# Kernel tuning notes

Measured on AMD Instinct MI355X. Metric: run time of the kernel, lower is better.

## Reference

```python
"""Two-layer interleaved hybrid streaming-encoder trunk.

Layer 0: pre-RMSNorm -> chunk-causal differential attention (QK-norm, partial rotary),
         SiLU-gated branch -> output projection -> residual add.
Layer 1: pre-RMSNorm -> forgetting attention (FoX; QK-norm, cumulative log-forget-gate bias,
         per-frame causal, no rotary), SiLU-gated branch -> output projection -> residual add.
Layer i uses mixer (i mod 2). Parameters are stacked over the layers that use each mixer.

Inputs:  x (BATCH, SEQ, D_MODEL) float32, positions (BATCH, SEQ) int32 (absolute stream positions)
Output:  (BATCH, SEQ, D_MODEL)
"""
import math
import jax, jax.numpy as jnp
from jax import lax

D_MODEL = 2048
BATCH = 8
SEQ = 2048
DEPTH = 2

CHUNK = 64
Q_BLOCK = 128
N_MIXERS = 2
ROPE_THETA = 500000.0
ROT_FRACTION = 4
EPS = 1e-6
BRANCH_WIDTH = D_MODEL

DIFF_HEAD_DIM = 128
DIFF_HEADS = BRANCH_WIDTH // (2 * DIFF_HEAD_DIM)
FOX_HEAD_DIM = 128
FOX_HEADS = BRANCH_WIDTH // FOX_HEAD_DIM

N_LAYERS_A = (DEPTH + 1) // 2
N_LAYERS_B = DEPTH // 2


def rms_norm(x, gain):
    xf = x.astype(jnp.float32)
    y = xf * lax.rsqrt(jnp.mean(xf * xf, axis=-1, keepdims=True) + EPS)
    return (y * gain.astype(jnp.float32)).astype(x.dtype)


def partial_rope(x, positions):
    rot = x.shape[-1] // ROT_FRACTION
    half = rot // 2
    inv_freq = ROPE_THETA ** (-jnp.arange(half, dtype=jnp.float32) / half)
    ang = positions.astype(jnp.float32)[:, :, None, None] * inv_freq
    cos, sin = jnp.cos(ang), jnp.sin(ang)
    xr = x[..., :rot].astype(jnp.float32)
    x1, x2 = xr[..., :half], xr[..., half:]
    xr = jnp.concatenate([x1 * cos - x2 * sin, x2 * cos + x1 * sin], axis=-1)
    return jnp.concatenate([xr.astype(x.dtype), x[..., rot:]], axis=-1)


def chunk_causal_diff_attention(q1, q2, k1, k2, v, lam):
    S = q1.shape[1]
    scale = q1.shape[-1] ** -0.5
    outs = []
    for start in range(0, S, Q_BLOCK):
        end = start + Q_BLOCK
        mask = (jnp.arange(end) // CHUNK)[None, :] <= (jnp.arange(start, end) // CHUNK)[:, None]

        def attn_map(q, k):
            s = jnp.einsum("bqhd,bkhd->bhqk", q[:, start:end].astype(jnp.float32),
                           k[:, :end].astype(jnp.float32)) * scale
            return jax.nn.softmax(jnp.where(mask, s, -jnp.inf), axis=-1)

        p = attn_map(q1, k1) - lam * attn_map(q2, k2)
        outs.append(jnp.einsum("bhqk,bkhe->bqhe", p.astype(v.dtype), v[:, :end]))
    return jnp.concatenate(outs, axis=1)


def forgetting_attention(q, k, v, log_f):
    S = q.shape[1]
    scale = q.shape[-1] ** -0.5
    cum = jnp.transpose(jnp.cumsum(log_f, axis=1), (0, 2, 1))
    outs = []
    for start in range(0, S, Q_BLOCK):
        end = start + Q_BLOCK
        mask = jnp.arange(end)[None, :] <= jnp.arange(start, end)[:, None]
        s = jnp.einsum("bqhd,bkhd->bhqk", q[:, start:end].astype(jnp.float32),
                       k[:, :end].astype(jnp.float32)) * scale
        s = s + (cum[:, :, start:end, None] - cum[:, :, None, :end])
        p = jax.nn.softmax(jnp.where(mask, s, -jnp.inf), axis=-1)
        outs.append(jnp.einsum("bhqk,bkhd->bqhd", p.astype(v.dtype), v[:, :end]))
    return jnp.concatenate(outs, axis=1)


def diff_attn_layer(x, positions, norm_g, w_in, q_norm_g, k_norm_g,
                    lq1, lk1, lq2, lk2, sub_norm_g, w_out, layer_idx):
    B, S, _ = x.shape
    lambda_init = 0.8 - 0.6 * math.exp(-0.3 * layer_idx)
    h = rms_norm(x, norm_g)
    q, k, v, gate = jnp.split(h @ w_in, 4, axis=-1)
    q = partial_rope(rms_norm(q.reshape(B, S, 2 * DIFF_HEADS, DIFF_HEAD_DIM), q_norm_g), positions)
    k = partial_rope(rms_norm(k.reshape(B, S, 2 * DIFF_HEADS, DIFF_HEAD_DIM), k_norm_g), positions)
    q = q.reshape(B, S, DIFF_HEADS, 2, DIFF_HEAD_DIM)
    k = k.reshape(B, S, DIFF_HEADS, 2, DIFF_HEAD_DIM)
    v = v.reshape(B, S, DIFF_HEADS, 2 * DIFF_HEAD_DIM)
    lam = (jnp.exp(jnp.sum(lq1.astype(jnp.float32) * lk1.astype(jnp.float32)))
           - jnp.exp(jnp.sum(lq2.astype(jnp.float32) * lk2.astype(jnp.float32)))
           + lambda_init)
    o = chunk_causal_diff_attention(q[:, :, :, 0], q[:, :, :, 1], k[:, :, :, 0], k[:, :, :, 1], v, lam)
    o = rms_norm(o, sub_norm_g) * (1.0 - lambda_init)
    o = o.reshape(B, S, BRANCH_WIDTH) * jax.nn.silu(gate)
    return x + o @ w_out


def forgetting_attn_layer(x, norm_g, w_in, f_bias, q_norm_g, k_norm_g, w_out):
    B, S, _ = x.shape
    h = rms_norm(x, norm_g)
    proj = h @ w_in
    q, k, v, gate = jnp.split(proj[..., :4 * BRANCH_WIDTH], 4, axis=-1)
    log_f = jax.nn.log_sigmoid(proj[..., 4 * BRANCH_WIDTH:].astype(jnp.float32)
                               + f_bias.astype(jnp.float32))
    q = rms_norm(q.reshape(B, S, FOX_HEADS, FOX_HEAD_DIM), q_norm_g)
    k = rms_norm(k.reshape(B, S, FOX_HEADS, FOX_HEAD_DIM), k_norm_g)
    v = v.reshape(B, S, FOX_HEADS, FOX_HEAD_DIM)
    o = forgetting_attention(q, k, v, log_f).reshape(B, S, BRANCH_WIDTH) * jax.nn.silu(gate)
    return x + o @ w_out


def setup_inputs(seed: int = 0) -> dict:
    key = jax.random.key(seed)
    ks = jax.random.split(key, 20)
    f32 = jnp.float32
    NA, NB = N_LAYERS_A, N_LAYERS_B

    def gain(k, shape):
        return 1.0 + 0.02 * jax.random.normal(k, shape, f32)

    x = jax.random.normal(ks[0], (BATCH, SEQ, D_MODEL), f32)
    offsets = jax.random.randint(ks[1], (BATCH, 1), 0, 64, dtype=jnp.int32) * CHUNK
    positions = (offsets + jnp.arange(SEQ, dtype=jnp.int32)[None, :]).astype(jnp.int32)
    return {
        "x": x,
        "positions": positions,
        "a_norm": gain(ks[2], (NA, D_MODEL)),
        "a_w_in": jax.random.normal(ks[3], (NA, D_MODEL, 4 * BRANCH_WIDTH), f32) * D_MODEL ** -0.5,
        "a_q_norm": gain(ks[4], (NA, DIFF_HEAD_DIM)),
        "a_k_norm": gain(ks[5], (NA, DIFF_HEAD_DIM)),
        "a_lambda_q1": 0.1 * jax.random.normal(ks[6], (NA, DIFF_HEAD_DIM), f32),
        "a_lambda_k1": 0.1 * jax.random.normal(ks[7], (NA, DIFF_HEAD_DIM), f32),
        "a_lambda_q2": 0.1 * jax.random.normal(ks[8], (NA, DIFF_HEAD_DIM), f32),
        "a_lambda_k2": 0.1 * jax.random.normal(ks[9], (NA, DIFF_HEAD_DIM), f32),
        "a_sub_norm": gain(ks[10], (NA, 2 * DIFF_HEAD_DIM)),
        "a_w_out": jax.random.normal(ks[11], (NA, BRANCH_WIDTH, D_MODEL), f32) * BRANCH_WIDTH ** -0.5,
        "b_norm": gain(ks[12], (NB, D_MODEL)),
        "b_w_in": jax.random.normal(ks[13], (NB, D_MODEL, 4 * BRANCH_WIDTH + FOX_HEADS), f32) * D_MODEL ** -0.5,
        "b_f_bias": jax.random.uniform(ks[14], (NB, FOX_HEADS), f32, minval=1.0, maxval=5.0),
        "b_q_norm": gain(ks[15], (NB, FOX_HEAD_DIM)),
        "b_k_norm": gain(ks[16], (NB, FOX_HEAD_DIM)),
        "b_w_out": jax.random.normal(ks[17], (NB, BRANCH_WIDTH, D_MODEL), f32) * BRANCH_WIDTH ** -0.5,
    }


def reference(x, positions, a_norm, a_w_in, a_q_norm, a_k_norm, a_lambda_q1, a_lambda_k1,
              a_lambda_q2, a_lambda_k2, a_sub_norm, a_w_out, b_norm, b_w_in, b_f_bias,
              b_q_norm, b_k_norm, b_w_out):
    for i in range(DEPTH):
        j = i // N_MIXERS
        if i % N_MIXERS == 0:
            x = diff_attn_layer(x, positions, a_norm[j], a_w_in[j], a_q_norm[j], a_k_norm[j],
                                a_lambda_q1[j], a_lambda_k1[j], a_lambda_q2[j], a_lambda_k2[j],
                                a_sub_norm[j], a_w_out[j], layer_idx=i)
        else:
            x = forgetting_attn_layer(x, b_norm[j], b_w_in[j], b_f_bias[j], b_q_norm[j],
                                      b_k_norm[j], b_w_out[j])
    return x
```

## Files before the change

### kernel.hip

```cpp
#include <hip/hip_runtime.h>
#include <hip/hip_cooperative_groups.h>
#include <cstdio>
#include <cstdint>

typedef unsigned short bf16_t;
typedef short bf16x8 __attribute__((ext_vector_type(8)));
typedef float f32x4 __attribute__((ext_vector_type(4)));

constexpr int NB = 8, SEQ = 2048, DM = 2048, M = NB * SEQ;
constexpr int NQKVG = 8192, NFG = 16;
constexpr float EPS = 1e-6f;
constexpr float LAMBDA_INIT = 0.2f;
constexpr float ATT_SCALE = 0.08838834764831845f;

constexpr size_t MiB = 1u << 20;
constexpr size_t WS_MISC = 0;
constexpr size_t WS_ROPE_COS = 1 * MiB, WS_ROPE_SIN = 2 * MiB, WS_LOGF = 3 * MiB, WS_CUM = 4 * MiB;
constexpr size_t WS_W1T = 8 * MiB, WS_W2T = 40 * MiB, WS_W3T = 48 * MiB, WS_W4T = 81 * MiB;
constexpr size_t WS_XB = 96 * MiB, WS_Q = 160 * MiB, WS_K = 224 * MiB, WS_V = 288 * MiB, WS_G = 352 * MiB, WS_AO = 416 * MiB, WS_END = 480 * MiB;

__device__ __forceinline__ unsigned short f2bf(float f) { unsigned u = __float_as_uint(f); return (unsigned short)((u + 0x7fffu + ((u >> 16) & 1u)) >> 16); }
__device__ __forceinline__ float bf2f(unsigned short h) { return __uint_as_float((unsigned)h << 16); }

__device__ __forceinline__ void sincos_acc(float ang, float& c, float& s) {
// ... 408 lines not shown
      PV_MM(2); }
    { PV_RD(3);
      for (int r = 0; r < 16; ++r) x0[r] = __builtin_amdgcn_exp2f(x0[r]);
      PV_MM(3); }
#undef PV_RD
#undef PV_MM
#undef TRRD
}
__device__ __forceinline__ void psm_fix(f32x16& p0, f32x16& p1, float mnL) {
    constexpr float C2 = 1.4426950408889634f * SCALE;
    for (int r = 0; r < 16; ++r) p0[r] = fmaf(p0[r], C2, mnL); for (int r = 0; r < 16; ++r) p1[r] = fmaf(p1[r], C2, mnL);
    for (int r = 0; r < 16; ++r) p0[r] = __builtin_amdgcn_exp2f(p0[r]);
}
__device__ __forceinline__ void fsm_fix(f32x16& p0, f32x16& p1, bf16x8& pa0, bf16x8& pa1, bf16x8& pa2, bf16x8& pa3) {
    for (int r = 0; r < 16; ++r) p1[r] = __builtin_amdgcn_exp2f(p1[r]);
#define PK4(P, B_, OUT) do { unsigned a0 = cvtpk(P[B_+0], P[B_+1]), a1 = cvtpk(P[B_+2], P[B_+3]);                          \
        unsigned b0 = cvtpk(P[B_+4], P[B_+5]), b1 = cvtpk(P[B_+6], P[B_+7]);                                             \
        auto r0 = __builtin_amdgcn_permlane32_swap(a0, b0, false, false); auto r1 = __builtin_amdgcn_permlane32_swap(a1, b1, false, false); \
        u32x4 w = {r0[0], r1[0], r0[1], r1[1]}; OUT = *reinterpret_cast<bf16x8*>(&w); } while (0)
    PK4(p0, 0, pa0); PK4(p0, 8, pa1); PK4(p1, 0, pa2); PK4(p1, 8, pa3);
#undef PK4
}
template <int VB>
__device__ __forceinline__ void pv_smf(f32x16* o, int vb0, bf16x8 pa0, bf16x8 pa1, bf16x8 pa2, bf16x8 pa3, f32x16& x0, f32x16& x1, float mnL) {
    constexpr float C2 = 1.4426950408889634f * SCALE;
#define TRRD(dst, off) asm volatile("ds_read_b64_tr_b16 %0, %1 offset:%2" : "=&v"(dst) : "v"(vb0), "i"(off) : "memory")
#define PV_RD(d0) s16x4 l0, l1, l2, l3, h0, h1, h2, h3; { constexpr int b_ = VB * SHM_V + v_rd_off(d0, 0, 0); \
        TRRD(l0, b_); TRRD(h0, b_ + 2048); TRRD(l1, b_ + 4096); TRRD(h1, b_ + 6144); TRRD(l2, b_ + 8192); TRRD(h2, b_ + 10240); TRRD(l3, b_ + 12288); TRRD(h3, b_ + 14336); } SBAR()
#define PV_MM(d0) SBAR(); asm volatile("s_waitcnt lgkmcnt(0)" ::: "memory"); SBAR();   \
        o[d0] = __builtin_amdgcn_mfma_f32_32x32x16_bf16(pa0, (bf16x8){l0[0], l0[1], l0[2], l0[3], h0[0], h0[1], h0[2], h0[3]}, o[d0], 0, 0, 0);   \
        o[d0] = __builtin_amdgcn_mfma_f32_32x32x16_bf16(pa1, (bf16x8){l1[0], l1[1], l1[2], l1[3], h1[0], h1[1], h1[2], h1[3]}, o[d0], 0, 0, 0);   \
        o[d0] = __builtin_amdgcn_mfma_f32_32x32x16_bf16(pa2, (bf16x8){l2[0], l2[1], l2[2], l2[3], h2[0], h2[1], h2[2], h2[3]}, o[d0], 0, 0, 0);   \
        o[d0] = __builtin_amdgcn_mfma_f32_32x32x16_bf16(pa3, (bf16x8){l3[0], l3[1], l3[2], l3[3], h3[0], h3[1], h3[2], h3[3]}, o[d0], 0, 0, 0)
    { PV_RD(0); for (int r = 0; r < 16; ++r) x0[r] = fmaf(x0[r], C2, mnL); PV_MM(0); }
    { PV_RD(1); for (int r = 0; r < 16; ++r) x1[r] = fmaf(x1[r], C2, mnL); PV_MM(1); }
    { PV_RD(2); for (int r = 0; r < 8; ++r) x0[r] = __builtin_amdgcn_exp2f(x0[r]); PV_MM(2); }
    { PV_RD(3); for (int r = 8; r < 16; ++r) x0[r] = __builtin_amdgcn_exp2f(x0[r]); PV_MM(3); }
#undef PV_RD
#undef PV_MM
#undef TRRD
}
struct BlockRef { const bf16_t* Q; const bf16_t* K; const bf16_t* V; int P0; int row0; int head; int step; int jlo; };
struct Seam { bf16x8 qr[8]; bf16x8 st_v0, st_v1, st_k0, st_k1; };
#define ROW(p, k0, rr) ((p) + (size_t)((k0) + (rr)) * PITCH + sc)
#define VMW() asm volatile("s_waitcnt vmcnt(0)" ::: "memory")
#define VMWN(n) asm volatile("s_waitcnt vmcnt(%0)" :: "i"(n) : "memory")
#define SLOAD_H(Kp, Vp, k0) do { S.st_v0 = *(const bf16x8*)ROW(Vp, k0, sr); S.st_v1 = *(const bf16x8*)ROW(Vp, k0, 32 + sr);              \
                         S.st_k0 = *(const bf16x8*)ROW(Kp, k0, sr); S.st_k1 = *(const bf16x8*)ROW(Kp, k0, 32 + sr); } while (0)
#define SWRITE_HK(bf) do { *(bf16x8*)(K_lds + (bf) * SHM_K + kws) = S.st_k0; *(bf16x8*)(K_lds + (bf) * SHM_K + kws + 32 * 256) = S.st_k1; } while (0)
#define SWRITE_HV(bf) do { *(bf16x8*)(V_lds + (bf) * SHM_V + vst0) = S.st_v0; *(bf16x8*)(V_lds + (bf) * SHM_V + vst1) = S.st_v1; } while (0)
#define SWRITE_H(bf) do { SWRITE_HV(bf); SWRITE_HK(bf); } while (0)
template <int MODE>
__device__ __forceinline__ void attn_prime(const BlockRef& cur, char* lds, Seam& S, const int wave_s) {
    const int tid = make_tid(wave_s); const int wid = __builtin_amdgcn_readfirstlane(tid >> 6), lane = tid & 63, r32 = lane & 31, hi = lane >> 5;
    const int sr = tid >> 4, sc = (tid & 15) * 8, kws = KSWZ(sr, sc * 2); char* K_lds = lds + 2 * SHM_V;
    for (int d0 = 0; d0 < 8; ++d0) S.qr[d0] = *(const bf16x8*)(cur.Q + (size_t)(wid * QBLK + r32) * PITCH + d0 * 16 + hi * 8);
    SLOAD_H(cur.K, cur.V, (MODE == 1 ? cur.P0 + 3 * KVBLK : 0)); VMW(); SWRITE_HK(0);
    __syncthreads();
}
template <int MODE, class Epi, bool FIXM = false>
__device__ __forceinline__ void attn_block(const BlockRef& cur, const BlockRef& nxt, char* lds, Seam& S, const Epi& epi, const int wave_s) {
    constexpr bool BIAS = MODE == 1;
    const int tid = make_tid(wave_s); const int wid = __builtin_amdgcn_readfirstlane(tid >> 6), lane = tid & 63, r32 = lane & 31, hi = lane >> 5;
    const int NTF = cur.P0 / KVBLK + 4, NT = NTF - (MODE == 1 ? cur.jlo : 0);
    const int qlo = cur.P0 + wid * QBLK;
    const int qlimw = MODE == 0 ? (qlo | 63) : qlo;
    const int qm = (MODE == 0 ? (qlo | 63) : qlo + r32) - 4 * hi;
    char* V_lds = lds; char* K_lds = lds + 2 * SHM_V;
    float* ws = (float*)(lds + OFF_WS) + wid * 64; float* li_l = ws, * al_l = ws + 32;
    const float* btab = (const float*)(lds + OFF_BIAS) + 4 * hi;
    float m_reg = -1e30f, l_reg = 0; f32x16 o[4] = {};
    float2* stat = (float2*)(lds + OFF_BIAS) + (wid * 2 + (cur.step & 1)) * 32;
    float mnLf = 0.f, mA_ = 0.f, alA_ = 1.f; (void)mnLf; (void)mA_; (void)alA_;
    if constexpr (FIXM) { const float2 ml = stat[r32]; m_reg = ml.x; l_reg = ml.y; mnLf = -ml.x * (1.4426950408889634f * SCALE); }
    const int sr = tid >> 4, sc = (tid & 15) * 8, vst0 = v_st(sr, sc), vst1 = v_st(32 + sr, sc), kws = KSWZ(sr, sc * 2);
    const int vb0 = (int)(uintptr_t)V_lds + v_rd_base(lane);
    const bf16_t* Kh = cur.K; const bf16_t* Vh = cur.V;
#define RESC(a) do { if constexpr (!FIXM) if (__any((a) < 1.f)) { if (hi == 0) al_l[r32] = (a); asm volatile("s_waitcnt lgkmcnt(0)" ::: "memory");              \
                     for (int d_ = 0; d_ < 4; ++d_) for (int r = 0; r < 16; ++r) o[d_][r] *= al_l[crow(r, hi)]; } } while (0)
#define KBASE(t) ((MODE == 1 ? NTF - 1 - (t) : (t)) * KVBLK)
#define MASKT(P0_, P1_, t) do { const int kb_ = KBASE(t); if (kb_ + KVBLK - 1 > qlimw) { asm volatile("; mask tile"); mask_tile(P0_, P1_, qm - kb_); } } while (0)
#define SEAM_K0() do { VMWN(8); SWRITE_HK(0); SBAR(); } while (0)
    f32x16 pA0, pA1, pB0, pB1; float mnA = 0.f, mnB = 0.f, alA = 1.f, alB = 1.f; bf16x8 pa0, pa1, pa2, pa3; (void)mnA; (void)mnB;
    if (wid >= 4) __builtin_amdgcn_s_setprio(1);
#define A_QKT(KB, X0, X1, t) qkt<KB, BIAS>(X0, X1, K_lds, r32, hi, S.qr, btab + KBASE(t))
#define A_PV(VB) pv_tile<VB>(o, vb0, pa0, pa1, pa2, pa3)
#define A_PSM(X0, X1, mnX, alX) do { if constexpr (FIXM) psm_fix(X0, X1, mnLf); else partialSM(X0, X1, m_reg, mnX, alX); } while (0)
#define A_FSM(Y0, Y1, alY) do { if constexpr (FIXM) fsm_fix(Y0, Y1, pa0, pa1, pa2, pa3); else finishSM(Y0, Y1, alY, l_reg, pa0, pa1, pa2, pa3); } while (0)
#define A_PVSM(VB, X0, X1, mnX, alX) do { if constexpr (FIXM) pv_smf<VB>(o, vb0, pa0, pa1, pa2, pa3, X0, X1, mnLf); else pv_sm<VB>(o, vb0, pa0, pa1, pa2, pa3, X0, X1, m_reg, mnX, alX); } while (0)
#define A_SLOAD(Kp, Vp, k0) SLOAD_H(Kp, Vp, k0)
#define A_SWRITE(bf) do { VMW(); SWRITE_H(bf); } while (0)
#define A_SYNC() __syncthreads()
    SWRITE_HV(0); SBAR();
    A_SLOAD(Kh, Vh, KBASE(1));
    SBAR(); A_QKT(0, pA0, pA1, 0);
    MASKT(pA0, pA1, 0); A_PSM(pA0, pA1, mnA, alA);
    A_SWRITE(1);
    A_SYNC();
#define HALF_STEP(PX0, PX1, mnX, alX, PY0, PY1, alY, t, KB, VB, SB) do {                                                      \
        SBAR(); A_QKT(KB, PX0, PX1, t);                                                                                      \
        A_FSM(PY0, PY1, alY); SBAR();                                                                                         \
        if ((t) + 1 < NT) { A_SLOAD(Kh, Vh, KBASE((t) + 1)); SBAR(); }                                                        \
        MASKT(PX0, PX1, (t)); A_PVSM(VB, PX0, PX1, mnX, alX);                                                                 \
        A_SYNC();                                                                                                             \
        if ((t) + 1 < NT) { A_SWRITE(SB); }                                                                                   \
        RESC(alX); A_SYNC(); } while (0)
    for (int t = 1; t + 1 < NT; t += 2) {
        HALF_STEP(pB0, pB1, mnB, alB, pA0, pA1, alA, t, 1, 0, 0);
        HALF_STEP(pA0, pA1, mnA, alA, pB0, pB1, alB, t + 1, 0, 1, 1);
    }
    SBAR(); A_QKT(1, pB0, pB1, NT - 1); SBAR();
    SLOAD_H(nxt.K, nxt.V, (MODE == 1 ? nxt.P0 + 3 * KVBLK : 0)); SBAR();
#pragma unroll
    for (int d0 = 0; d0 < 8; ++d0) S.qr[d0] = *(const bf16x8*)(nxt.Q + (size_t)(wid * QBLK + r32) * PITCH + d0 * 16 + hi * 8);
    SBAR();
    A_FSM(pA0, pA1, alA); SBAR();
    MASKT(pB0, pB1, NT - 1); A_PVSM(0, pB0, pB1, mnB, alB); __syncthreads(); RESC(alB);
    A_FSM(pB0, pB1, alB); SBAR(); A_PV(1);
    SBAR(); SEAM_K0();
    f32x16 tp[4]; int lane_e = lane; asm volatile("" : "+v"(lane_e));
    epi.prefetch(tp, cur, wid, lane_e);
    if constexpr (MODE == 0 && !FIXM) { if (hi == 0) stat[r32] = make_float2(m_reg, l_reg); }
    if (hi == 0) li_l[r32] = l_reg; asm volatile("s_waitcnt lgkmcnt(0)" ::: "memory");
#pragma unroll
    for (int r = 0; r < 16; ++r) { const float rl = __builtin_amdgcn_rcpf(li_l[crow(r, hi)]);
#pragma unroll
        for (int d0 = 0; d0 < 4; ++d0) o[d0][r] *= rl; }
    epi(o, tp, cur, lds, wid, lane_e);
    __builtin_amdgcn_s_setprio(0);
    __syncthreads();
#undef A_QKT
#undef A_PV
#undef A_PVSM
#undef A_PSM
#undef A_FSM
#undef A_SLOAD
#undef A_SWRITE
#undef A_SYNC
#undef RESC
#undef KBASE
#undef MASKT
#undef SEAM_K0
#undef HALF_STEP
}
#undef ROW
#undef VMW
#undef VMWN
#undef SLOAD_H
#undef SWRITE_HK
#undef SWRITE_HV
#undef SWRITE_H
template <int SM>
__device__ __forceinline__ void store_tile(const f32x16* val, char* lds, int wid, int lane, const bf16_t* __restrict__ gate, bf16_t* __restrict__ dst, unsigned rowbase  , int colbase, const float* __restrict__ colscale, const float* rowscale  ) {
    const int r32 = lane & 31, hi = lane >> 5; float* stg = (float*)(lds + OFF_STG) + wid * 2048;
    const int c4 = (lane & 15) * 4; const unsigned off0 = (rowbase + (unsigned)(lane >> 4)) * (unsigned)PITCH + (unsigned)(colbase + c4);
    uint2 g[2][8];
    if (SM >= 1) {
#pragma unroll
        for (int hh = 0; hh < 2; ++hh)
#pragma unroll
            for (int i = 0; i < 8; ++i) g[hh][i] = *(const uint2*)(gate + off0 + (unsigned)(4 * i) * PITCH + hh * 64); }
#pragma unroll
    for (int hh = 0; hh < 2; ++hh) {
#pragma unroll
        for (int r = 0; r < 16; ++r) { const int row = crow(r, hi); stg[row * 64 + r32] = val[2 * hh][r]; stg[row * 64 + 32 + r32] = val[2 * hh + 1][r]; }
        asm volatile("s_waitcnt lgkmcnt(0)" ::: "memory");
        f32x4 cs = (f32x4){1.f, 1.f, 1.f, 1.f}; if (SM == 2) cs = *(const f32x4*)(colscale + hh * 64 + c4);
#pragma unroll
        for (int i = 0; i < 8; ++i) { const int row = 4 * i + (lane >> 4); f32x4 v = *(const f32x4*)(stg + row * 64 + c4);
            if (SM == 2) { const float rsc = rowscale[row]; v = v * rsc * cs; }
            if (SM >= 1) { const uint2 gg = g[hh][i]; v[0] *= __uint_as_float(gg.x << 16); v[1] *= __uint_as_float(gg.x & 0xffff0000u); v[2] *= __uint_as_float(gg.y << 16); v[3] *= __uint_as_float(gg.y & 0xffff0000u); }
            uint2 w; w.x = cvtpk(v[0], v[1]); w.y = cvtpk(v[2], v[3]);
            *(uint2*)(dst + off0 + (unsigned)(4 * i) * PITCH + hh * 64) = w; }
        asm volatile("s_waitcnt lgkmcnt(0)" ::: "memory");
    }
}
__device__ __forceinline__ void rescale_rows(char* lds, int wid, int lane, const bf16_t* __restrict__ gate, bf16_t* dst, unsigned rowbase, int colbase, const float* __restrict__ colscale, const float* rowscale) {
    const int c4 = (lane & 15) * 4; const unsigned off0 = (rowbase + (unsigned)(lane >> 4)) * (unsigned)PITCH + (unsigned)(colbase + c4);
    uint2 a[2][8], g[2][8];
#pragma unroll
    for (int hh = 0; hh < 2; ++hh)
#pragma unroll
        for (int i = 0; i < 8; ++i) { a[hh][i] = *(const uint2*)(dst + off0 + (unsigned)(4 * i) * PITCH + hh * 64); g[hh][i] = *(const uint2*)(gate + off0 + (unsigned)(4 * i) * PITCH + hh * 64); }
#pragma unroll
    for (int hh = 0; hh < 2; ++hh) { const f32x4 cs = *(const f32x4*)(colscale + hh * 64 + c4);
#pragma unroll
        for (int i = 0; i < 8; ++i) { const float rsc = rowscale[4 * i + (lane >> 4)]; const uint2 aa = a[hh][i], gg = g[hh][i];
            uint2 w; w.x = cvtpk(__uint_as_float(aa.x << 16) * rsc * cs[0] * __uint_as_float(gg.x << 16), __uint_as_float(aa.x & 0xffff0000u) * rsc * cs[1] * __uint_as_float(gg.x & 0xffff0000u));
                     w.y = cvtpk(__uint_as_float(aa.y << 16) * rsc * cs[2] * __uint_as_float(gg.y << 16), __uint_as_float(aa.y & 0xffff0000u) * rsc * cs[3] * __uint_as_float(gg.y & 0xffff0000u));
            *(uint2*)(dst + off0 + (unsigned)(4 * i) * PITCH + hh * 64) = w; } }
}
struct EpiNullA { __device__ __forceinline__ void prefetch(f32x16*, const BlockRef&, int, int) const {}
    __device__ __forceinline__ void operator()(f32x16* o, f32x16*, const BlockRef&, char*, int, int) const { asm volatile("" :: "v"(o[0]), "v"(o[1]), "v"(o[2]), "v"(o[3])); } };
struct EpiFox { const bf16_t* G; bf16_t* AO;
    __device__ __forceinline__ void prefetch(f32x16*, const BlockRef&, int, int) const {}
    __device__ __forceinline__ void operator()(f32x16* o, f32x16*, const BlockRef& cur, char* lds, int wid, int lane) const {
        store_tile<1>(o, lds, wid, lane, G, AO, (unsigned)(cur.row0 + wid * QBLK), cur.head * 128, nullptr, nullptr); } };

__device__ __forceinline__ float half_sum32(float v) {
    v += __int_as_float(__builtin_amdgcn_ds_swizzle(__float_as_int(v), 0x041f)); v += __int_as_float(__builtin_amdgcn_ds_swizzle(__float_as_int(v), 0x081f));
    v += __int_as_float(__builtin_amdgcn_ds_swizzle(__float_as_int(v), 0x101f)); v += __int_as_float(__builtin_amdgcn_ds_swizzle(__float_as_int(v), 0x201f));
    v += __int_as_float(__builtin_amdgcn_ds_swizzle(__float_as_int(v), 0x401f)); return v;
}
struct EpiDiff { const bf16_t* G; bf16_t* AO; const float* gsub; float lam;
    __device__ __forceinline__ void prefetch(f32x16*, const BlockRef&, int, int) const {}
    __device__ __forceinline__ void operator()(f32x16* o, f32x16*, const BlockRef& cur, char* lds, int wid, int lane) const {
        const int r32 = lane & 31, hi = lane >> 5; const int step = cur.step;
        u32x4* sA = (u32x4*)(lds + OFF_STG + wid * 8192) + lane;
        float* ssq_l = (float*)(lds + OFF_SSQ) + wid * 32;
        const unsigned rowbase = (unsigned)(cur.row0 + wid * QBLK);
        if ((step & 1) == 0) {
#pragma unroll
            for (int k = 0; k < 8; ++k) { u32x4 w; w.x = cvtpk(o[0][2 * k], o[1][2 * k]); w.y = cvtpk(o[2][2 * k], o[3][2 * k]); w.z = cvtpk(o[0][2 * k + 1], o[1][2 * k + 1]); w.w = cvtpk(o[2][2 * k + 1], o[3][2 * k + 1]); sA[k * 64] = w; }
        } else {
            const bool fin = step == 3;
#pragma unroll
            for (int k = 0; k < 8; ++k) { const u32x4 w = sA[k * 64];
#pragma unroll
                for (int e = 0; e < 2; ++e) { const int r = 2 * k + e; const unsigned w0 = e ? w.z : w.x, w1 = e ? w.w : w.y;
                    const float d0_ = __uint_as_float(w0 << 16) - lam * o[0][r], d1_ = __uint_as_float(w0 & 0xffff0000u) - lam * o[1][r];
                    const float d2_ = __uint_as_float(w1 << 16) - lam * o[2][r], d3_ = __uint_as_float(w1 & 0xffff0000u) - lam * o[3][r];
                    o[0][r] = d0_; o[1][r] = d1_; o[2][r] = d2_; o[3][r] = d3_;
                    float p = half_sum32((d0_ * d0_ + d1_ * d1_) + (d2_ * d2_ + d3_ * d3_));
                    const float prev = ssq_l[crow(r, hi)]; asm volatile("s_waitcnt lgkmcnt(0)" ::: "memory");
                    const float val = fin ? 0.8f * __builtin_amdgcn_rsqf((p + prev) * (1.0f / 256.f) + 1e-6f) : p;
                    if (r32 == 0) ssq_l[crow(r, hi)] = val; } }
// ... 196 lines not shown
#ifdef REPEAT_PHASE
#define REP(k) for (int rep_ = 0; rep_ < ((k) == REPEAT_PHASE ? 2 : 1); ++rep_)
#else
#define REP(k)
#endif
    if (IN(0)) REP(0) {
        PHASE_IDS();
        const int gw = bx * NWAVES + wave, NGW = G * NWAVES;
        LAS float* scr = (LAS float*)(lds + wave * 16640);
        constexpr int NIT = 32 * 128 + 32 * 32 + 32 * 129 + 32 * 32;
        if (gw < NIT) {
            int it = gw; P0Item cur; f32x4 v[16]; float gv[16];
            p0_decode(it, a, ws, cur); p0_load(cur, lane, v, gv);
            for (;;) {
                const int itn = it + NGW; const bool more = itn < NIT;
                P0Item nxt = cur; f32x4 vn[16]; float gn[16];
                if (more) { p0_decode(itn, a, ws, nxt); p0_load(nxt, lane, vn, gn); }
                p0_emit(cur, lane, v, gv, scr);
                if (!more) break;
                cur = nxt; it = itn;
#pragma unroll
                for (int i = 0; i < 16; ++i) { v[i] = vn[i]; gv[i] = gn[i]; }
            }
        }
        { const float* x = (const float*)a.in[0]; bf16_t* xb = (bf16_t*)(ws + WS_XB);
          int row = gw; f32x4 v[8];
          if (row < M) {
            { const f32x4* xr = (const f32x4*)(x + (size_t)row * DM) + lane;
#pragma unroll
              for (int j = 0; j < 8; ++j) v[j] = xr[64 * j]; }
            for (;;) {
                const int rown = row + NGW; const bool more = rown < M; f32x4 vn[8];
                if (more) { const f32x4* xr = (const f32x4*)(x + (size_t)rown * DM) + lane;
#pragma unroll
                    for (int j = 0; j < 8; ++j) vn[j] = xr[64 * j]; }
                float s = 0.f;
#pragma unroll
                for (int j = 0; j < 8; ++j) s += v[j].x * v[j].x + v[j].y * v[j].y + v[j].z * v[j].z + v[j].w * v[j].w;
#pragma unroll
                for (int o = 1; o < 64; o <<= 1) s += __shfl_xor(s, o);
                const float rs = 1.0f / sqrtf(s * (1.0f / DM) + EPS);
                uint2* o8 = (uint2*)(xb + (size_t)row * DM) + lane;
#pragma unroll
                for (int j = 0; j < 8; ++j) { uint2 w; w.x = pk2(v[j].x * rs, v[j].y * rs); w.y = pk2(v[j].z * rs, v[j].w * rs); o8[64 * j] = w; }
                if (!more) break;
                row = rown;
#pragma unroll
                for (int j = 0; j < 8; ++j) v[j] = vn[j];
            } } }
        { const int* pos = (const int*)a.in[1];
          for (int idx = bx * NTHREADS + tid; idx < M * 16; idx += G * NTHREADS) {
            const int row = idx >> 4, i = idx & 15;
            const float inv_freq = (float)exp(-(double)i / 16.0 * log(500000.0));
            float c, s; sincos_acc((float)pos[row] * inv_freq, c, s);
            ((float*)(ws + WS_ROPE_COS))[idx] = c; ((float*)(ws + WS_ROPE_SIN))[idx] = s; }
          if (bx == 0 && wave == 0) {
            const float* lq1 = (const float*)a.in[6]; const float* lk1 = (const float*)a.in[7]; const float* lq2 = (const float*)a.in[8]; const float* lk2 = (const float*)a.in[9];
            float p = lq1[lane] * lk1[lane] + lq1[lane + 64] * lk1[lane + 64], q = lq2[lane] * lk2[lane] + lq2[lane + 64] * lk2[lane + 64];
#pragma unroll
            for (int o = 1; o < 64; o <<= 1) { p += __shfl_xor(p, o); q += __shfl_xor(q, o); }
            if (lane == 0) ((float*)(ws + WS_MISC))[0] = expf(p) - expf(q) + LAMBDA_INIT; } }
        if (BOTH(0)) GRID_BAR();
    }

    if (IN(1)) REP(1) {
        PHASE_IDS();
#ifdef PROBE_GEMM_NOEPI
        { pg8::Gemm g{(const bf16_t*)(ws + WS_XB), (const bf16_t*)(ws + WS_W1T), M, NQKVG, DM}; pg8::StaticOrder S; S.init(M, NQKVG, G, bx, WGM_BIG); pg8::EpiNull E;
          pg8::gemm_phase<pg8::EpiNull, pg8::StaticOrder, true, PG8_SP2>(lds, g, S, E, tid); }
#endif
        pg8::Gemm g{(const bf16_t*)(ws + WS_XB), (const bf16_t*)(ws + WS_W1T), M, NQKVG, DM}; pg8::StaticOrder S; S.init(M, NQKVG, G, bx, WGM_BIG);
        pg8::EpiQKVG<true, false> E{(bf16_t*)(ws + WS_Q), (bf16_t*)(ws + WS_K), (bf16_t*)(ws + WS_V), (bf16_t*)(ws + WS_G), (const float*)(ws + WS_MISC + 65536),
                                    (const float*)a.in[4], (const float*)a.in[5], (const float*)(ws + WS_ROPE_COS), (const float*)(ws + WS_ROPE_SIN), (LAS float*)(lds + EPI_OFF)};
        pg8::gemm_phase<pg8::EpiQKVG<true, false>, pg8::StaticOrder, true, PG8_SP2>(lds, g, S, E, tid);
        if (BOTH(1)) GROUP_BAR();
    }
    if (IN(2)) REP(2) {
        char* ldsg = (char*)lds_raw;
        const bf16_t* Qb = (const bf16_t*)(ws + WS_Q); const bf16_t* Kb = (const bf16_t*)(ws + WS_K); const bf16_t* Vb = (const bf16_t*)(ws + WS_V);
        const att::EpiDiff epi{(const bf16_t*)(ws + WS_G), (bf16_t*)(ws + WS_AO), (const float*)a.in[10], *(const float*)(ws + WS_MISC)};
        constexpr int NITEMS = 256;
        if (bx < NITEMS) {
            att::Seam S; att::BlockRef cur = diff_ref(bx, 0, Qb, Kb, Vb);
            att::attn_prime<0>(cur, ldsg, S, wave_s);
            for (int L = bx; L < NITEMS; L += G)
                for (int qsel = 0; qsel < 2; ++qsel) {
                    for (int p = 0; p < 2; ++p) { const int s = qsel * 4 + p;
                        const att::BlockRef nxt = diff_ref(L, s + 1, Qb, Kb, Vb);
                        att::attn_block<0, att::EpiDiff, false>(cur, nxt, ldsg, S, epi, wave_s); cur = nxt; }
                    for (int p = 2; p < 4; ++p) { const int s = qsel * 4 + p; const bool last_of_item = s == 7, more_item = L + G < NITEMS;
                        const att::BlockRef nxt = !last_of_item ? diff_ref(L, s + 1, Qb, Kb, Vb) : (more_item ? diff_ref(L + G, 0, Qb, Kb, Vb) : cur);
                        att::attn_block<0, att::EpiDiff, true>(cur, nxt, ldsg, S, epi, wave_s); cur = nxt; }
                }
        }
        if (BOTH(2)) GROUP_BAR();
    }
    if (IN(3)) REP(3) {
        PHASE_IDS();
        pg8::Gemm g{(const bf16_t*)(ws + WS_AO), (const bf16_t*)(ws + WS_W2T), M, DM, DM}; pg8::StaticOrder S; S.init(M, DM, G, bx, WGM_SMALL);
        pg8::EpiResMid E{(const float*)a.in[0], (bf16_t*)(ws + WS_XB), (float*)(ws + WS_SSQP), (LAS float*)(lds + EPI_OFF)};
        pg8::gemm_phase<pg8::EpiResMid, pg8::StaticOrder, true, PG8_SP2>(lds, g, S, E, tid);
        if (BOTH(3)) GROUP_BAR();
    }
    if (IN(4)) REP(4) {
        PHASE_IDS();
        {
            const bf16_t* xb = (const bf16_t*)(ws + WS_XB); const bf16_t* wf = (const bf16_t*)(ws + WS_W3T) + (size_t)NQKVG * DM;
            const float* ssqp = (const float*)(ws + WS_SSQP); float* logf_ = (float*)(ws + WS_LOGF); const float* fb = (const float*)a.in[14];
            LAS float* P = (LAS float*)(lds + EPI_OFF);
            for (int rr = bx; rr < M / 64; rr += G) { const int r0 = (G == 256) ? (rr & 7) * SEQ + (rr >> 3) * 64 : rr * 64;
                const int mt = wave & 3, kh = wave >> 2, ar = lane & 15, kq = lane >> 4;
                const bf16_t* ap = xb + (size_t)(r0 + 16 * mt + ar) * DM + kh * 1024 + 8 * kq; const bf16_t* bp = wf + (size_t)ar * DM + kh * 1024 + 8 * kq;
                f32x4 c = (f32x4){0.f, 0.f, 0.f, 0.f};
#pragma unroll 8
                for (int k = 0; k < 1024; k += 32) c = __builtin_amdgcn_mfma_f32_16x16x32_bf16(*(const bf16x8*)(ap + k), *(const bf16x8*)(bp + k), c, 0, 0, 0);
                if (kh == 1) { *(LAS f32x4*)(P + (mt * 64 + lane) * 4) = c; }
                __syncthreads();
                if (kh == 0) { const f32x4 o = *(const LAS f32x4*)(P + (mt * 64 + lane) * 4); const float b = fb[ar];
#pragma unroll
                    for (int j = 0; j < 4; ++j) { const int row = r0 + 16 * mt + 4 * kq + j;
                        const f32x4 pa = *(const f32x4*)(ssqp + (size_t)row * 8), pb = *(const f32x4*)(ssqp + (size_t)row * 8 + 4);
                        const float rs = 1.0f / sqrtf(((pa[0] + pa[1]) + (pa[2] + pa[3]) + (pb[0] + pb[1]) + (pb[2] + pb[3])) * (1.0f / 2048.f) + EPS);
                        const float z = (c[j] + o[j]) * rs + b;
                        logf_[((size_t)(row >> 11) * 16 + ar) * SEQ + (row & (SEQ - 1))] = fminf(z, 0.f) - log1pf(expf(-fabsf(z))); } }
                __syncthreads();
            }
        }
        pg8::Gemm g{(const bf16_t*)(ws + WS_XB), (const bf16_t*)(ws + WS_W3T), M, NQKVG, DM}; pg8::StaticOrder S; S.init(M, NQKVG, G, bx, WGM_BIG);
        pg8::EpiQKVG<false, true> E{(bf16_t*)(ws + WS_Q), (bf16_t*)(ws + WS_K), (bf16_t*)(ws + WS_V), (bf16_t*)(ws + WS_G), (const float*)(ws + WS_SSQP),
                                    (const float*)a.in[15], (const float*)a.in[16], nullptr, nullptr, (LAS float*)(lds + EPI_OFF)};
        pg8::gemm_phase<pg8::EpiQKVG<false, true>, pg8::StaticOrder, true, PG8_SP2>(lds, g, S, E, tid);
        if (BOTH(4)) GROUP_BAR();
    }
    if (IN(5)) REP(5) {
        char* ldsg = (char*)lds_raw;
        const bf16_t* Qb = (const bf16_t*)(ws + WS_Q); const bf16_t* Kb = (const bf16_t*)(ws + WS_K); const bf16_t* Vb = (const bf16_t*)(ws + WS_V);
        const att::EpiFox epi{(const bf16_t*)(ws + WS_G), (bf16_t*)(ws + WS_AO)};
        constexpr int NITEMS = 512;
        const int* ord = (const int*)(ldsg + att::OFF_SSQ + 1024 + 64);
        fox_setup((const float*)a.in[14], (const float*)a.in[15], (const float*)a.in[16], ldsg, wave_s);
        int L = bx, pass = 0;
        if (L < NITEMS) {
            att::Seam S; att::BlockRef cur = fox_ref(L, 0, ord, Qb, Kb, Vb);
            att::attn_prime<1>(cur, ldsg, S, wave_s);
            for (;;) {
                const bool more_pass = pass == 0, more_item = L + G < NITEMS, last = !more_pass && !more_item;
                const int Ln = more_pass ? L : (more_item ? L + G : L), passn = more_pass ? 1 : 0;
                const att::BlockRef nxt = last ? cur : fox_ref(Ln, passn, ord, Qb, Kb, Vb);
                if (pass == 0) fox_bias((const float*)(ws + WS_LOGF) + (size_t)((L & 7) * 16 + cur.head) * SEQ, ldsg, wave_s);
                cur.jlo = __builtin_amdgcn_readfirstlane(fox_jlo(cur.P0, ldsg));
                att::attn_block<1>(cur, nxt, ldsg, S, epi, wave_s);
                if (last) break;
                cur = nxt; L = Ln; pass = passn;
            }
        }
        if (BOTH(5)) GROUP_BAR();
    }
    if (IN(6)) {
        PHASE_IDS();
        pg8::Gemm g{(const bf16_t*)(ws + WS_AO), (const bf16_t*)(ws + WS_W4T), M, DM, DM}; pg8::StaticOrder S; S.init(M, DM, G, bx, WGM_SMALL);
        pg8::EpiResOut E{(const bf16_t*)(ws + WS_XB), a.out};
        pg8::gemm_phase<pg8::EpiResOut, pg8::StaticOrder, true, PG8_SP2>(lds, g, S, E, tid);
    }
#undef IN
#undef BOTH
}

static int mk_grid() {
    static int grid = 0;
    if (grid == 0) {
        int dev = 0, cus = 0, per_cu = 0;
        if (hipGetDevice(&dev) != hipSuccess || hipDeviceGetAttribute(&cus, hipDeviceAttributeMultiprocessorCount, dev) != hipSuccess) { fprintf(stderr, "mk: device query failed\n"); grid = -1; return grid; }
        if (hipFuncSetAttribute((const void*)mk_fwd, hipFuncAttributeMaxDynamicSharedMemorySize, LDS_BYTES) != hipSuccess) { fprintf(stderr, "mk: hipFuncSetAttribute failed\n"); grid = -1; return grid; }
        if (hipOccupancyMaxActiveBlocksPerMultiprocessor(&per_cu, (const void*)mk_fwd, NTHREADS, LDS_BYTES) != hipSuccess || per_cu < 1) { fprintf(stderr, "mk: occupancy query says %d\n", per_cu); grid = -1; return grid; }
        (void)hipGetLastError();
        grid = cus;
        fprintf(stderr, "mk: cus %d per_cu %d grid %d\n", cus, per_cu, grid);
    }
    return grid;
}
static void mk_launch(void* const* d_in, void* d_out, void* d_ws, int ph_lo, int ph_hi, int li, hipStream_t stream) {
    const int grid = mk_grid(); if (grid <= 0) return;
    Args a{}; for (int i = 0; i < 18; ++i) a.in[i] = d_in[i];
    a.out = (float*)d_out; a.ws = (unsigned char*)d_ws; a.ph_lo = ph_lo; a.ph_hi = ph_hi; a.li = li;
    void* args[] = {&a};
    hipError_t e = hipLaunchCooperativeKernel((const void*)mk_fwd, dim3(grid), dim3(NTHREADS), args, LDS_BYTES, stream);
    if (e != hipSuccess) fprintf(stderr, "mk: cooperative launch failed: %s\n", hipGetErrorString(e));
}

extern "C" void kernel_launch(void* const* d_in, const int* in_sizes, int n_in, void* d_out, int out_size, void* d_ws, size_t ws_size, hipStream_t stream) {
    if (n_in != 18 || in_sizes[0] != M * DM || out_size != M * DM || ws_size < WS_END) { fprintf(stderr, "kernel_launch: unexpected shapes (n_in %d, in0 %d, out %d, ws %zu)\n", n_in, n_in > 0 ? in_sizes[0] : -1, out_size, ws_size); return; }
    (void)hipMemsetAsync((char*)d_ws + WS_BAR, 0, 4 * XCD_BAR_WORDS * 4, stream);
#ifdef PROBE_PHASE
    mk_launch(d_in, d_out, d_ws, 0, PROBE_PHASE + 1, 0, stream); mk_launch(d_in, d_out, d_ws, PROBE_PHASE, 7, 1, stream);
#else
    mk_launch(d_in, d_out, d_ws, 0, 7, 0, stream);
#endif
}
```

Before: 1.839 ms.

## Add ping-pong wave-group attention pipeline with staggered matrix and softmax sections

Adds a new attention block routine in which two wave groups run out of phase. One group's matrix section (QK^T and PV MFMAs with LDS reads) overlaps the other group's softmax and LDS staging section, separated by explicit barriers and fine-grained lgkmcnt waits. Both the differential and forgetting attention phases switch to this routine and its new priming function, and the old s_setprio hint is removed. This aims to raise MFMA utilisation by hiding softmax and LDS traffic, at the cost of many more barriers and more complex register pressure and scheduling.

New measurement: 1.800 ms. 2.1% less time.

```diff
diff --git a/kernel.hip b/kernel.hip
--- a/kernel.hip
+++ b/kernel.hip
@@ -514,7 +514,6 @@
 #define MASKT(P0_, P1_, t) do { const int kb_ = KBASE(t); if (kb_ + KVBLK - 1 > qlimw) { asm volatile("; mask tile"); mask_tile(P0_, P1_, qm - kb_); } } while (0)
 #define SEAM_K0() do { VMWN(8); SWRITE_HK(0); SBAR(); } while (0)
     f32x16 pA0, pA1, pB0, pB1; float mnA = 0.f, mnB = 0.f, alA = 1.f, alB = 1.f; bf16x8 pa0, pa1, pa2, pa3; (void)mnA; (void)mnB;
-    if (wid >= 4) __builtin_amdgcn_s_setprio(1);
 #define A_QKT(KB, X0, X1, t) qkt<KB, BIAS>(X0, X1, K_lds, r32, hi, S.qr, btab + KBASE(t))
 #define A_PV(VB) pv_tile<VB>(o, vb0, pa0, pa1, pa2, pa3)
 #define A_PSM(X0, X1, mnX, alX) do { if constexpr (FIXM) psm_fix(X0, X1, mnLf); else partialSM(X0, X1, m_reg, mnX, alX); } while (0)
@@ -559,7 +558,6 @@
 #pragma unroll
         for (int d0 = 0; d0 < 4; ++d0) o[d0][r] *= rl; }
     epi(o, tp, cur, lds, wid, lane_e);
-    __builtin_amdgcn_s_setprio(0);
     __syncthreads();
 #undef A_QKT
 #undef A_PV
@@ -574,6 +572,137 @@
 #undef MASKT
 #undef SEAM_K0
 #undef HALF_STEP
+}
+
+template <int MODE>
+__device__ __forceinline__ void attn_prime2(const BlockRef& cur, char* lds, Seam& S, const int wave_s) {
+    const int tid = make_tid(wave_s); const int wid = __builtin_amdgcn_readfirstlane(tid >> 6), lane = tid & 63, r32 = lane & 31, hi = lane >> 5;
+    const int sr = tid >> 4, sc = (tid & 15) * 8, kws = KSWZ(sr, sc * 2); char* K_lds = lds + 2 * SHM_V;
+    for (int d0 = 0; d0 < 8; ++d0) S.qr[d0] = *(const bf16x8*)(cur.Q + (size_t)(wid * QBLK + r32) * PITCH + d0 * 16 + hi * 8);
+    const int kb0 = MODE == 1 ? cur.P0 + 3 * KVBLK : 0, kb1 = MODE == 1 ? cur.P0 + 2 * KVBLK : KVBLK;
+    const bf16x8 ka = *(const bf16x8*)ROW(cur.K, kb0, sr), kb = *(const bf16x8*)ROW(cur.K, kb0, 32 + sr);
+    S.st_k0 = *(const bf16x8*)ROW(cur.K, kb1, sr); S.st_k1 = *(const bf16x8*)ROW(cur.K, kb1, 32 + sr);
+    S.st_v0 = *(const bf16x8*)ROW(cur.V, kb0, sr); S.st_v1 = *(const bf16x8*)ROW(cur.V, kb0, 32 + sr);
+    *(bf16x8*)(K_lds + kws) = ka; *(bf16x8*)(K_lds + kws + 32 * 256) = kb;
+    __syncthreads();
+}
+template <int MODE, class Epi, bool FIXM = false>
+__device__ __forceinline__ void attn_block2(const BlockRef& cur, const BlockRef& nxt, char* lds, Seam& S, const Epi& epi, const int wave_s) {
+    constexpr bool BIAS = MODE == 1;
+    const int tid = make_tid(wave_s); const int wid = __builtin_amdgcn_readfirstlane(tid >> 6), lane = tid & 63, r32 = lane & 31, hi = lane >> 5;
+    const int grp = wave_s >> 2;
+    const int NTF = cur.P0 / KVBLK + 4, NT = NTF - (MODE == 1 ? cur.jlo : 0);
+    const int NTFn = nxt.P0 / KVBLK + 4;
+    const int qlo = cur.P0 + wid * QBLK;
+    const int qlimw = MODE == 0 ? (qlo | 63) : qlo;
+    const int qm = (MODE == 0 ? (qlo | 63) : qlo + r32) - 4 * hi;
+    char* V_lds = lds; char* K_lds = lds + 2 * SHM_V;
+    float* ws = (float*)(lds + OFF_WS) + wid * 64; float* li_l = ws, * al_l = ws + 32;
+    const float* btab = (const float*)(lds + OFF_BIAS) + 4 * hi;
+    float m_reg = -1e30f, l_reg = 0; f32x16 o[4] = {};
+    float2* stat = (float2*)(lds + OFF_BIAS) + (wid * 2 + (cur.step & 1)) * 32;
+    float mnLf = 0.f; (void)mnLf;
+    if constexpr (FIXM) { const float2 ml = stat[r32]; m_reg = ml.x; l_reg = ml.y; mnLf = -ml.x * (1.4426950408889634f * SCALE); }
+    const int sr = tid >> 4, sc = (tid & 15) * 8, vst0 = v_st(sr, sc), vst1 = v_st(32 + sr, sc), kws = KSWZ(sr, sc * 2);
+    const int vb0 = (int)(uintptr_t)V_lds + v_rd_base(lane);
+    const int kbase = (int)(uintptr_t)lds, koff = KSWZ(r32, hi * 16);
+    const unsigned lo0 = (unsigned)(sr * PITCH + sc) * 2u, lo1 = lo0 + 32u * PITCH * 2u;
+    const bf16_t* Kh = cur.K; const bf16_t* Vh = cur.V;
+#define KBASE(t) ((MODE == 1 ? NTF - 1 - (t) : (t)) * KVBLK)
+#define KBASEN(t) ((MODE == 1 ? NTFn - 1 - (t) : (t)) * KVBLK)
+#define RESC(a) do { if (__any((a) < 1.f)) { if (hi == 0) al_l[r32] = (a); asm volatile("s_waitcnt lgkmcnt(0)" ::: "memory");              \
+                     for (int d_ = 0; d_ < 4; ++d_) for (int r = 0; r < 16; ++r) o[d_][r] *= al_l[crow(r, hi)]; } } while (0)
+#define MASKT(P0_, P1_, t) do { const int kb_ = KBASE(t); if (kb_ + KVBLK - 1 > qlimw) { asm volatile("; mask tile"); mask_tile(P0_, P1_, qm - kb_); } } while (0)
+#define BAR() do { asm volatile("s_waitcnt lgkmcnt(0)" ::: "memory"); __builtin_amdgcn_s_barrier(); asm volatile("" ::: "memory"); } while (0)
+#define LGK(n) asm volatile("s_waitcnt lgkmcnt(%0)" :: "i"(n) : "memory")
+    int jw = 0;
+#define LDPAIR(Kp, kk, Vp, vk) do { const char* kq_ = (const char*)((Kp) + (size_t)(kk) * PITCH); const char* vq_ = (const char*)((Vp) + (size_t)(vk) * PITCH);   \
+                                    S.st_k0 = *(const bf16x8*)(kq_ + lo0); S.st_k1 = *(const bf16x8*)(kq_ + lo1);                                                    \
+                                    S.st_v0 = *(const bf16x8*)(vq_ + lo0); S.st_v1 = *(const bf16x8*)(vq_ + lo1); } while (0)
+#define WSTEP() do { if (jw < NT) { VMW();                                                                                                  \
+            char* kd_ = K_lds + ((jw + 1) & 1) * SHM_K + kws; char* vd_ = V_lds + (jw & 1) * SHM_V;                                            \
+            *(bf16x8*)(kd_) = S.st_k0; *(bf16x8*)(kd_ + 32 * 256) = S.st_k1; *(bf16x8*)(vd_ + vst0) = S.st_v0; *(bf16x8*)(vd_ + vst1) = S.st_v1; \
+            asm volatile("" ::: "memory");                                                                                                    \
+            const int jn_ = jw + 1;                                                                                                           \
+            if (jn_ < NT) { const bool in_ = jn_ + 1 < NT; const bf16_t* kp_ = in_ ? Kh : nxt.K; const int kk_ = in_ ? KBASE(jn_ + 1) : KBASEN(0); \
+                            LDPAIR(kp_, kk_, Vh, KBASE(jn_)); }                                                                               \
+            else { LDPAIR(nxt.K, KBASEN(1), nxt.V, KBASEN(0)); } }                                                                            \
+        ++jw; } while (0)
+    f32x16 pX0, pX1; float mnX = 0.f, alX = 1.f; bf16x8 pa0, pa1, pa2, pa3; (void)mnX;
+#define TRRD(dst, off) asm volatile("ds_read_b64_tr_b16 %0, %1 offset:%2" : "=&v"(dst) : "v"(vb0), "i"(off) : "memory")
+#define RD8(P, VB, d0) do { constexpr int b_ = (VB) * SHM_V + v_rd_off(d0, 0, 0); TRRD(P##l0, b_); TRRD(P##h0, b_ + 2048); TRRD(P##l1, b_ + 4096); TRRD(P##h1, b_ + 6144);  \
+                            TRRD(P##l2, b_ + 8192); TRRD(P##h2, b_ + 10240); TRRD(P##l3, b_ + 12288); TRRD(P##h3, b_ + 14336); } while (0)
+#define MM4(P, d0) do {                                                                                                                          \
+        o[d0] = __builtin_amdgcn_mfma_f32_32x32x16_bf16(pa0, (bf16x8){P##l0[0], P##l0[1], P##l0[2], P##l0[3], P##h0[0], P##h0[1], P##h0[2], P##h0[3]}, o[d0], 0, 0, 0);   \
+        o[d0] = __builtin_amdgcn_mfma_f32_32x32x16_bf16(pa1, (bf16x8){P##l1[0], P##l1[1], P##l1[2], P##l1[3], P##h1[0], P##h1[1], P##h1[2], P##h1[3]}, o[d0], 0, 0, 0);   \
+        o[d0] = __builtin_amdgcn_mfma_f32_32x32x16_bf16(pa2, (bf16x8){P##l2[0], P##l2[1], P##l2[2], P##l2[3], P##h2[0], P##h2[1], P##h2[2], P##h2[3]}, o[d0], 0, 0, 0);   \
+        o[d0] = __builtin_amdgcn_mfma_f32_32x32x16_bf16(pa3, (bf16x8){P##l3[0], P##l3[1], P##l3[2], P##l3[3], P##h3[0], P##h3[1], P##h3[2], P##h3[3]}, o[d0], 0, 0, 0); } while (0)
+#define KRD(dst, ad, off) asm volatile("ds_read_b128 %0, %1 offset:%2" : "=&v"(dst) : "v"(ad), "i"(off) : "memory")
+#define KR4(P, KB, g) do { const int a0_ = kbase + (koff ^ ((2 * (g)) << 5)), a1_ = kbase + (koff ^ ((2 * (g) + 1) << 5)); constexpr int o_ = 2 * SHM_V + (KB) * SHM_K;    \
+        KRD(P##0, a0_, o_); KRD(P##1, a0_, o_ + 8192); KRD(P##2, a1_, o_); KRD(P##3, a1_, o_ + 8192); } while (0)
+#define QK4(P, g) do { pX0 = __builtin_amdgcn_mfma_f32_32x32x16_bf16(P##0, S.qr[2 * (g)], pX0, 0, 0, 0); pX1 = __builtin_amdgcn_mfma_f32_32x32x16_bf16(P##1, S.qr[2 * (g)], pX1, 0, 0, 0);   \
+        pX0 = __builtin_amdgcn_mfma_f32_32x32x16_bf16(P##2, S.qr[2 * (g) + 1], pX0, 0, 0, 0); pX1 = __builtin_amdgcn_mfma_f32_32x32x16_bf16(P##3, S.qr[2 * (g) + 1], pX1, 0, 0, 0); } while (0)
+#define M_SEC(KB, VB, t, QK_, PV_) do { s16x4 Al0, Ah0, Al1, Ah1, Al2, Ah2, Al3, Ah3, Bl0, Bh0, Bl1, Bh1, Bl2, Bh2, Bl3, Bh3;                   \
+        bf16x8 G00, G01, G02, G03, G10, G11, G12, G13, G20, G21, G22, G23;                                                                      \
+        if (PV_) { RD8(A, VB, 0); RD8(B, VB, 1); SBAR(); }                                                                                      \
+        if (QK_) { if constexpr (BIAS) { const float* bp_ = btab + KBASE(t);                                                                    \
+                       for (int g_ = 0; g_ < 4; ++g_) { const f32x4 a_ = *(const f32x4*)(bp_ + 8 * g_), b_ = *(const f32x4*)(bp_ + 32 + 8 * g_);  \
+                           pX0[4 * g_] = a_[0]; pX0[4 * g_ + 1] = a_[1]; pX0[4 * g_ + 2] = a_[2]; pX0[4 * g_ + 3] = a_[3];                        \
+                           pX1[4 * g_] = b_[0]; pX1[4 * g_ + 1] = b_[1]; pX1[4 * g_ + 2] = b_[2]; pX1[4 * g_ + 3] = b_[3]; }                      \
+                       asm volatile("" : "+v"(pX0), "+v"(pX1)); }                                                                               \
+                   else { pX0 = f32x16{}; pX1 = f32x16{}; } SBAR(); }                                                                            \
+        if (PV_) { LGK(8); SBAR(); MM4(A, 0); SBAR(); RD8(A, VB, 2); SBAR(); LGK(8); SBAR(); MM4(B, 1); SBAR(); RD8(B, VB, 3); SBAR();          \
+                   LGK(8); SBAR(); MM4(A, 2); SBAR(); }                                                                                         \
+        if (QK_) { KR4(G0, KB, 0); KR4(G1, KB, 1); SBAR(); }                                                                                    \
+        if (PV_) { if (QK_) LGK(8); else LGK(0); SBAR(); MM4(B, 3); SBAR(); }                                                                   \
+        if (QK_) { KR4(G2, KB, 2); SBAR(); LGK(8); SBAR(); QK4(G0, 0); SBAR(); KR4(G0, KB, 3); SBAR(); LGK(8); SBAR(); QK4(G1, 1); SBAR();             \
+                   LGK(4); SBAR(); QK4(G2, 2); SBAR(); LGK(0); SBAR(); QK4(G0, 3); SBAR(); } } while (0)
+#define V_SEC(t) do { MASKT(pX0, pX1, t);                                                                                                        \
+        if constexpr (FIXM) { psm_fix(pX0, pX1, mnLf); fsm_fix(pX0, pX1, pa0, pa1, pa2, pa3); }                                                  \
+        else { partialSM(pX0, pX1, m_reg, mnX, alX); finishSM(pX0, pX1, alX, l_reg, pa0, pa1, pa2, pa3); RESC(alX); }                            \
+        SBAR(); WSTEP(); } while (0)
+    if (grp) { WSTEP(); BAR(); }
+    M_SEC(0, 0, 0, true, false); BAR();
+    V_SEC(0); BAR();
+    for (int t = 1; t + 1 < NT; t += 2) {
+        M_SEC(1, 0, t, true, true); BAR();
+        V_SEC(t); BAR();
+        M_SEC(0, 1, t + 1, true, true); BAR();
+        V_SEC(t + 1); BAR();
+    }
+    M_SEC(1, 0, NT - 1, true, true); BAR();
+    V_SEC(NT - 1);
+#pragma unroll
+    for (int d0 = 0; d0 < 8; ++d0) S.qr[d0] = *(const bf16x8*)(nxt.Q + (size_t)(wid * QBLK + r32) * PITCH + d0 * 16 + hi * 8);
+    BAR();
+    M_SEC(0, 1, NT, false, true);
+    if (!grp) BAR();
+    f32x16 tp[4]; int lane_e = lane; asm volatile("" : "+v"(lane_e));
+    epi.prefetch(tp, cur, wid, lane_e);
+    if constexpr (MODE == 0 && !FIXM) { if (hi == 0) stat[r32] = make_float2(m_reg, l_reg); }
+    if (hi == 0) li_l[r32] = l_reg; asm volatile("s_waitcnt lgkmcnt(0)" ::: "memory");
+#pragma unroll
+    for (int r = 0; r < 16; ++r) { const float rl = __builtin_amdgcn_rcpf(li_l[crow(r, hi)]);
+#pragma unroll
+        for (int d0 = 0; d0 < 4; ++d0) o[d0][r] *= rl; }
+    epi(o, tp, cur, lds, wid, lane_e);
+    __syncthreads();
+#undef KBASE
+#undef KBASEN
+#undef RESC
+#undef MASKT
+#undef BAR
+#undef LGK
+#undef LDPAIR
+#undef WSTEP
+#undef TRRD
+#undef RD8
+#undef MM4
+#undef KRD
+#undef KR4
+#undef QK4
+#undef M_SEC
+#undef V_SEC
 }
 #undef ROW
 #undef VMW
@@ -936,15 +1065,15 @@
         constexpr int NITEMS = 256;
         if (bx < NITEMS) {
             att::Seam S; att::BlockRef cur = diff_ref(bx, 0, Qb, Kb, Vb);
-            att::attn_prime<0>(cur, ldsg, S, wave_s);
+            att::attn_prime2<0>(cur, ldsg, S, wave_s);
             for (int L = bx; L < NITEMS; L += G)
                 for (int qsel = 0; qsel < 2; ++qsel) {
                     for (int p = 0; p < 2; ++p) { const int s = qsel * 4 + p;
                         const att::BlockRef nxt = diff_ref(L, s + 1, Qb, Kb, Vb);
-                        att::attn_block<0, att::EpiDiff, false>(cur, nxt, ldsg, S, epi, wave_s); cur = nxt; }
+                        att::attn_block2<0, att::EpiDiff, false>(cur, nxt, ldsg, S, epi, wave_s); cur = nxt; }
                     for (int p = 2; p < 4; ++p) { const int s = qsel * 4 + p; const bool last_of_item = s == 7, more_item = L + G < NITEMS;
                         const att::BlockRef nxt = !last_of_item ? diff_ref(L, s + 1, Qb, Kb, Vb) : (more_item ? diff_ref(L + G, 0, Qb, Kb, Vb) : cur);
-                        att::attn_block<0, att::EpiDiff, true>(cur, nxt, ldsg, S, epi, wave_s); cur = nxt; }
+                        att::attn_block2<0, att::EpiDiff, true>(cur, nxt, ldsg, S, epi, wave_s); cur = nxt; }
                 }
         }
         if (BOTH(2)) GROUP_BAR();
@@ -996,14 +1125,14 @@
         int L = bx, pass = 0;
         if (L < NITEMS) {
             att::Seam S; att::BlockRef cur = fox_ref(L, 0, ord, Qb, Kb, Vb);
-            att::attn_prime<1>(cur, ldsg, S, wave_s);
+            att::attn_prime2<1>(cur, ldsg, S, wave_s);
             for (;;) {
                 const bool more_pass = pass == 0, more_item = L + G < NITEMS, last = !more_pass && !more_item;
                 const int Ln = more_pass ? L : (more_item ? L + G : L), passn = more_pass ? 1 : 0;
                 const att::BlockRef nxt = last ? cur : fox_ref(Ln, passn, ord, Qb, Kb, Vb);
                 if (pass == 0) fox_bias((const float*)(ws + WS_LOGF) + (size_t)((L & 7) * 16 + cur.head) * SEQ, ldsg, wave_s);
                 cur.jlo = __builtin_amdgcn_readfirstlane(fox_jlo(cur.P0, ldsg));
-                att::attn_block<1>(cur, nxt, ldsg, S, epi, wave_s);
+                att::attn_block2<1, att::EpiFox>(cur, nxt, ldsg, S, epi, wave_s);
                 if (last) break;
                 cur = nxt; L = Ln; pass = passn;
             }
```
